# Kernel optimization log

Measured on AMD Instinct MI355X. Metric: run time of the kernel, lower is better.

Reference implementation:

```python
"""Hybrid streaming-encoder trunk.

DEPTH pre-RMSNorm residual layers. Each layer has two sub-layers.
(1) A parallel two-branch token mixer. Both branches read the same normalised input through ONE combined input projection:
  A: chunked softmax attention over a 9-chunk key band (own chunk + 8 previous chunks), with a per-head bias indexed by clipped relative distance.
  B: chunked gated linear attention (GLA) with a low-rank data-dependent key-wise forget gate, per-head RMSNorm and a swish output gate.
  Each branch is projected to D_MODEL width. The two are merged by per-channel sigmoid gates computed from the input, then ONE output projection is applied.
(2) A squared-ReLU MLP.
A final RMSNorm follows the stack.

Input  x : (BATCH, SEQ, D_MODEL) float32
Output   : (BATCH, SEQ, D_MODEL)
"""
import jax
import jax.numpy as jnp
from jax import lax
import numpy as np

D_MODEL = 1024
BATCH = 8
SEQ = 2048
DEPTH = 4

CHUNK = 64
EPS = 1e-6

A_HEADS = 8
A_HEAD_DIM = 64
A_WIDTH = A_HEADS * A_HEAD_DIM
N_PREV_CHUNKS = 8
BAND = (N_PREV_CHUNKS + 1) * CHUNK
REL_CLIP = 128
N_REL = 2 * REL_CLIP + 1

B_HEADS = 4
B_KEY_DIM = 64
B_VAL_DIM = 128
B_KEY_WIDTH = B_HEADS * B_KEY_DIM
B_WIDTH = B_HEADS * B_VAL_DIM
GATE_RANK = 16
GATE_TAU = 16.0

N_BRANCH = 2
BRANCH_WIDTH = 512

D_FF = 4 * D_MODEL

IN_SPLITS = (A_WIDTH, A_WIDTH, A_WIDTH, B_KEY_WIDTH, B_KEY_WIDTH, B_WIDTH, B_WIDTH, GATE_RANK, D_MODEL, D_MODEL)
IN_COLS = 5136


def rmsnorm(x, g):
    xf = x.astype(jnp.float32)
    y = xf * lax.rsqrt(jnp.mean(xf * xf, axis=-1, keepdims=True) + EPS)
    return (y * g.astype(jnp.float32)).astype(x.dtype)


def _rel_index():
    i = np.arange(CHUNK)[:, None]
    kk = np.arange(BAND)[None, :]
    dist = N_PREV_CHUNKS * CHUNK + i - kk
    return (np.clip(dist, -REL_CLIP, REL_CLIP) + REL_CLIP).astype(np.int32)


def band_attention(q, k, v, rel_bias):
    """Chunk-causal banded softmax attention.
    q, k, v: (B, S, H, Dh); rel_bias: (H, N_REL). Returns (B, S, H*Dh)."""
    Bsz, S, H, Dh = q.shape
    n_c = S // CHUNK
    qc = q.reshape(Bsz, n_c, CHUNK, H, Dh)
    pad = ((0, 0), (N_PREV_CHUNKS, 0), (0, 0), (0, 0), (0, 0))
    kp = jnp.pad(k.reshape(Bsz, n_c, CHUNK, H, Dh), pad)
    vp = jnp.pad(v.reshape(Bsz, n_c, CHUNK, H, Dh), pad)
    band_idx = jnp.arange(n_c)[:, None] + jnp.arange(N_PREV_CHUNKS + 1)[None, :]
    kb = kp[:, band_idx].reshape(Bsz, n_c, BAND, H, Dh)
    vb = vp[:, band_idx].reshape(Bsz, n_c, BAND, H, Dh)
    s = jnp.einsum('bcqhd,bckhd->bhcqk', qc, kb).astype(jnp.float32) * (Dh ** -0.5)
    bias = rel_bias.astype(jnp.float32)[:, _rel_index()]
    s = s + bias[:, None, :, :]
    key_chunk = jnp.arange(n_c)[:, None] - N_PREV_CHUNKS + (jnp.arange(BAND) // CHUNK)[None, :]
    valid = key_chunk >= 0
    s = jnp.where(valid[None, None, :, None, :], s, -1e30)
    p = jax.nn.softmax(s, axis=-1).astype(v.dtype)
    o = jnp.einsum('bhcqk,bckhd->bcqhd', p, vb)
    return o.reshape(Bsz, S, H * Dh)


def gla(q, k, v, log_a):
    """Chunked gated linear attention (strictly causal recurrence).
    Recurrence: S_t = diag(a_t) S_{t-1} + k_t^T v_t,  o_t = q_t S_t.
    q, k, log_a: (B, S, H, Dk); v: (B, S, H, Dv). Returns (B, S, H, Dv) float32."""
    f32 = jnp.float32
    Bsz, S, H, Dk = q.shape
    Dv = v.shape[-1]
    n_c = S // CHUNK
    qc = q.reshape(Bsz, n_c, CHUNK, H, Dk).astype(f32) * (Dk ** -0.5)
    kc = k.reshape(Bsz, n_c, CHUNK, H, Dk).astype(f32)
    vc = v.reshape(Bsz, n_c, CHUNK, H, Dv).astype(f32)
    b = jnp.cumsum(log_a.reshape(Bsz, n_c, CHUNK, H, Dk).astype(f32), axis=2)
    b_last = b[:, :, -1]
    q_t = qc * jnp.exp(b)
    k_t = kc * jnp.exp(-b)
    k_end = kc * jnp.exp(b_last[:, :, None] - b)
    att = jnp.einsum('bcihd,bcjhd->bchij', q_t, k_t)
    causal = jnp.tril(jnp.ones((CHUNK, CHUNK), dtype=bool))
    att = jnp.where(causal, att, 0.0)
    o_intra = jnp.einsum('bchij,bcjhv->bcihv', att, vc)
    d_state = jnp.einsum('bcjhd,bcjhv->bchdv', k_end, vc)

    def step(state, inp):
        ds_c, decay_c = inp
        return decay_c[..., None] * state + ds_c, state

    s0 = jnp.zeros((Bsz, H, Dk, Dv), f32)
    _, s_prev = lax.scan(step, s0, (jnp.swapaxes(d_state, 0, 1), jnp.swapaxes(jnp.exp(b_last), 0, 1)))
    s_prev = jnp.swapaxes(s_prev, 0, 1)
    o_inter = jnp.einsum('bcihd,bchdv->bcihv', q_t, s_prev)
    return (o_intra + o_inter).reshape(Bsz, S, H, Dv)


def hybrid_mixer(h, w_in, rel_bias, w_gate_lr, b_gate, gla_norm_g, w_branch, w_out):
    Bsz, S, _ = h.shape
    proj = h @ w_in
    split_at = np.cumsum(np.array(IN_SPLITS))[:-1].tolist()
    qa, ka, va, qb, kb, vb, rb, lrb, ga, gb = jnp.split(proj, split_at, axis=-1)
    y_a = band_attention(qa.reshape(Bsz, S, A_HEADS, A_HEAD_DIM),
                         ka.reshape(Bsz, S, A_HEADS, A_HEAD_DIM),
                         va.reshape(Bsz, S, A_HEADS, A_HEAD_DIM), rel_bias)
    log_a = jax.nn.log_sigmoid((lrb @ w_gate_lr + b_gate).astype(jnp.float32)) / GATE_TAU
    o_b = gla(qb.reshape(Bsz, S, B_HEADS, B_KEY_DIM),
              kb.reshape(Bsz, S, B_HEADS, B_KEY_DIM),
              vb.reshape(Bsz, S, B_HEADS, B_VAL_DIM),
              log_a.reshape(Bsz, S, B_HEADS, B_KEY_DIM))
    o_b = o_b * lax.rsqrt(jnp.mean(o_b * o_b, axis=-1, keepdims=True) + EPS)
    o_b = o_b * gla_norm_g.astype(jnp.float32).reshape(B_HEADS, B_VAL_DIM)
    y_b = (o_b.reshape(Bsz, S, B_WIDTH) * jax.nn.silu(rb.astype(jnp.float32))).astype(h.dtype)
    u_a = y_a @ w_branch[0]
    u_b = y_b @ w_branch[1]
    merged = jax.nn.sigmoid(ga) * u_a + jax.nn.sigmoid(gb) * u_b
    return merged @ w_out


def sqrelu_mlp(h, w_up, w_down):
    return jnp.square(jax.nn.relu(h @ w_up)) @ w_down


def setup_inputs(seed: int = 0) -> dict:
    key = jax.random.key(seed)
    ks = jax.random.split(key, 13)

    def nrm(k, shape, scale):
        return scale * jax.random.normal(k, shape, jnp.float32)

    return {
        "x": nrm(ks[0], (BATCH, SEQ, D_MODEL), 1.0),
        "mix_norm_g": 1.0 + nrm(ks[1], (DEPTH, D_MODEL), 0.02),
        "w_in": nrm(ks[2], (DEPTH, D_MODEL, IN_COLS), D_MODEL ** -0.5),
        "rel_bias": nrm(ks[3], (DEPTH, A_HEADS, N_REL), 0.1),
        "w_gate_lr": nrm(ks[4], (DEPTH, GATE_RANK, B_KEY_WIDTH), GATE_RANK ** -0.5),
        "b_gate": nrm(ks[5], (DEPTH, B_KEY_WIDTH), 0.5),
        "gla_norm_g": 1.0 + nrm(ks[6], (DEPTH, B_WIDTH), 0.02),
        "w_branch": nrm(ks[7], (DEPTH, N_BRANCH, BRANCH_WIDTH, D_MODEL), BRANCH_WIDTH ** -0.5),
        "w_out": nrm(ks[8], (DEPTH, D_MODEL, D_MODEL), D_MODEL ** -0.5),
        "mlp_norm_g": 1.0 + nrm(ks[9], (DEPTH, D_MODEL), 0.02),
        "w_up": nrm(ks[10], (DEPTH, D_MODEL, D_FF), D_MODEL ** -0.5),
        "w_down": nrm(ks[11], (DEPTH, D_FF, D_MODEL), D_FF ** -0.5),
        "final_norm_g": 1.0 + nrm(ks[12], (D_MODEL,), 0.02),
    }


def reference(x, mix_norm_g, w_in, rel_bias, w_gate_lr, b_gate, gla_norm_g, w_branch, w_out,
              mlp_norm_g, w_up, w_down, final_norm_g):
    res = x
    for l in range(DEPTH):
        h = rmsnorm(res, mix_norm_g[l])
        res = res + hybrid_mixer(h, w_in[l], rel_bias[l], w_gate_lr[l], b_gate[l], gla_norm_g[l],
                                 w_branch[l], w_out[l])
        h = rmsnorm(res, mlp_norm_g[l])
        res = res + sqrelu_mlp(h, w_up[l], w_down[l])
    return rmsnorm(res, final_norm_g)
```

## Files before the change

### kernel.hip

```cpp
#include <hip/hip_runtime.h>
#include <cstdio>
#include <cstdint>
#ifndef CFG_BATCH
#define CFG_BATCH 8
#endif
#ifndef CFG_SEQ
#define CFG_SEQ 2048
#endif
constexpr int BATCH = CFG_BATCH, SEQ = CFG_SEQ, DM = 1024, DEPTH = 4, NCH = SEQ / 64, M = BATCH * SEQ;
constexpr int O_QA = 0, O_VB = O_QA + 256 * 512, O_KA = O_VB + 256 * 512, O_VA = O_KA + 256 * 512, O_QB = O_VA + 256 * 512, O_KB = O_QB + 256 * 256, O_RB = O_KB + 256 * 256, O_LA = O_RB + 256 * 512,
              O_GA = O_LA + 256 * 512  , O_GB = O_GA + 256 * 1024, PBE = O_GB + 256 * 1024;
constexpr int LDH = 4096 + 64;
constexpr int NREL = 257, DFF = 4096, INC = 5136, NIN = 5120;
constexpr int NITEM = BATCH * NCH * 4;
constexpr float EPS = 1e-6f, LOG2E = 1.4426950408889634f, LN2 = 0.6931471805599453f;
constexpr int NW = 8, NT = 512;

typedef unsigned short bf16_t;
typedef unsigned u32x2 __attribute__((ext_vector_type(2)));
typedef unsigned u32x4 __attribute__((ext_vector_type(4)));
typedef float f32x2 __attribute__((ext_vector_type(2)));

#ifdef EMU
#define DEV inline
// ... 108 lines not shown
    }
}

struct ConvD { const float* W; bf16_t* WT; const float* gain; float scale; int ldw, K, ldt, k0, n0, gate; };
DEV ConvD conv_decode(const Ptrs& P, int lrest, int lin, int n_rest, int n_in, int it) {
    ConvD d; int r = it, nblk; d.gain = nullptr; d.scale = 1.f; d.gate = 0;
    if (r < n_rest) {
        if (r < 256) { d.W = P.wbr + (size_t)(2 * lrest) * 512 * DM; d.ldw = DM; d.K = 512; nblk = 32; d.WT = P.Wbr_t(); }
        else if (r < 512) { r -= 256; d.W = P.wbr + (size_t)(2 * lrest + 1) * 512 * DM; d.ldw = DM; d.K = 512; nblk = 32; d.WT = P.Wbr_t() + (size_t)DM * 512; }
        else if (r < 1024) { r -= 512; d.W = P.wout + (size_t)lrest * DM * DM; d.ldw = DM; d.K = DM; nblk = 32; d.WT = P.Wo_t(); }
        else if (r < 3072) { r -= 1024; d.W = P.wup + (size_t)lrest * DM * DFF; d.ldw = DFF; d.K = DM; nblk = 128; d.WT = P.Wup_t(); d.gain = P.mlp_g + lrest * DM; }
        else { r -= 3072; d.W = P.wdn + (size_t)lrest * DFF * DM; d.ldw = DM; d.K = DFF; nblk = 32; d.WT = P.Wdn_t(); }
    } else {
        r -= n_rest; const float* W0 = P.w_in + (size_t)lin * DM * INC; d.gain = P.mix_g + lin * DM; d.ldw = INC; d.K = DM; d.W = W0; d.WT = P.Win_t(); nblk = 1;
        if (r >= n_in) { d.gate = 1; r -= n_in; }
        else if (r < 256) { nblk = 16; d.scale = 0.125f * LOG2E; }
        else if (r < 768) { r -= 256; d.W = W0 + 512; nblk = 32; d.WT = P.Win_t() + (size_t)512 * DM; }
        else if (r < 896) { r -= 768; d.W = W0 + 1536; nblk = 8; d.WT = P.Win_t() + (size_t)1536 * DM; d.scale = 0.125f; }
        else if (r < 1536) { r -= 896; d.W = W0 + 1792; nblk = 40; d.WT = P.Win_t() + (size_t)1792 * DM; }
        else { r -= 1536; d.W = W0 + 3088; nblk = 64; d.WT = P.Win_t() + (size_t)3072 * DM; }
    }
    d.ldt = d.K == DFF ? LDH : d.K;
    if (d.gate) { d.k0 = r; d.n0 = 0; } else { d.k0 = 64 * (r / nblk); d.n0 = 32 * (r % nblk); }
    return d;
}
DEV void conv_load(const ConvD& d, f32x4 (&v)[8], int lane) {
    const float* src = d.W + (size_t)(d.k0 + (lane >> 3)) * d.ldw + d.n0 + 4 * (lane & 7);
#pragma unroll
    for (int i = 0; i < 8; ++i) v[i] = NT_LOAD_F4(src + (size_t)(8 * i) * d.ldw);
}
DEV void conv_finish(const ConvD& d, const f32x4 (&v)[8], LAS float* scr, int lane) {
#pragma unroll
    for (int i = 0; i < 8; ++i) { const int kk = 8 * i + (lane >> 3); const float g = d.gain ? d.gain[d.k0 + kk] * d.scale : d.scale; LAS float* s = scr + kk * 33 + 4 * (lane & 7);
        s[0] = v[i][0] * g; s[1] = v[i][1] * g; s[2] = v[i][2] * g; s[3] = v[i][3] * g; }
    WAVE_LDS_SYNC();
    const int c = lane & 7;
#pragma unroll
    for (int j = 0; j < 4; ++j) { const int n = (lane >> 3) + 8 * j; const LAS float* s = scr + (8 * c) * 33 + n;
        u32x4 o; o[0] = cvtpk(s[0 * 33], s[1 * 33]); o[1] = cvtpk(s[2 * 33], s[3 * 33]); o[2] = cvtpk(s[4 * 33], s[5 * 33]); o[3] = cvtpk(s[6 * 33], s[7 * 33]);
        *(u32x4*)(d.WT + (size_t)(d.n0 + n) * d.ldt + d.k0 + 8 * c) = o; }
    WAVE_LDS_SYNC();
}
DEV void conv_lr_item(const float* w_in_l, const float* gain, bf16_t* Wlr_t, int it, int lane) {
#pragma unroll 1
    for (int j = 0; j < 4; ++j) { const int k = it * 256 + j * 64 + lane; const float g = gain[k]; const f32x4* src = (const f32x4*)(w_in_l + (size_t)k * INC + 3072);
#pragma unroll
        for (int q = 0; q < 4; ++q) { const f32x4 v = src[q];
#pragma unroll
            for (int e = 0; e < 4; ++e) Wlr_t[(size_t)(4 * q + e) * DM + k] = (bf16_t)(cvtpk(v[e] * g, 0.f) & 0xffffu); } }
}
DEV void conv_phase(const Ptrs& P, int lrest, int lin, LAS float* scr, int gw, int ngw, int lane) {
    const int n_rest = lrest >= 0 ? 5120 : 0, n_in = lin < DEPTH ? 2560 : 0, total = n_rest + n_in + (lin < DEPTH ? 4 : 0);
    int it = gw; if (it >= total) return;
    ConvD d = conv_decode(P, lrest, lin, n_rest, n_in, it); f32x4 v[8];
    if (!d.gate) conv_load(d, v, lane);
#pragma unroll 1
    for (;;) {
        const int itn = it + ngw; const bool more = itn < total; ConvD dn = d; f32x4 vn[8];
        if (more) { dn = conv_decode(P, lrest, lin, n_rest, n_in, itn); if (!dn.gate) conv_load(dn, vn, lane); }
        if (d.gate) conv_lr_item(d.W, d.gain, P.Wlr_t(), d.k0, lane); else conv_finish(d, v, scr, lane);
        if (!more) break;
        d = dn; it = itn;
#pragma unroll
        for (int i = 0; i < 8; ++i) v[i] = vn[i];
    }
}

constexpr int LR_PART = 0, LR_LRB = 8 * 64 * 16 * 4, LR_END = LR_LRB + 64 * 16 * 4;
DEV void lr_item(const Ptrs& P, int layer, lds_t lds, int bc) {
    int tid_ = threadIdx.x; OPAQUE_V(tid_); const int tid = tid_, lane = tid & 63, w = tid >> 6, l15 = lane & 15, lq = lane >> 4;
    const size_t row0 = (size_t)bc * 64;
    f32x4 acc[4];
#pragma unroll
    for (int m = 0; m < 4; ++m) acc[m] = (f32x4){0.f, 0.f, 0.f, 0.f};
#pragma unroll
    for (int ks = 0; ks < 4; ++ks) { const int k = 128 * w + 32 * ks + 8 * lq;
        const bf16x8 b = *(const bf16x8*)(P.Wlr_t() + (size_t)l15 * DM + k);
#pragma unroll
        for (int m = 0; m < 4; ++m) { const bf16x8 a = *(const bf16x8*)(P.XN + (row0 + 16 * m + l15) * DM + k); acc[m] = MFMA16(a, b, acc[m]); } }
    LAS float* part = (LAS float*)(lds + LR_PART); LAS float* lrb = (LAS float*)(lds + LR_LRB);
#pragma unroll
    for (int m = 0; m < 4; ++m)
#pragma unroll
        for (int r = 0; r < 4; ++r) part[(w * 64 + 16 * m + 4 * lq + r) * 16 + l15] = acc[m][r];
    __syncthreads();
    const unsigned long long* ssq = P.SSQ + (size_t)(2 * layer) * M;
#pragma unroll
    for (int i = 0; i < 2; ++i) { const int o = tid + NT * i, t = o >> 4; float s = 0.f;
#pragma unroll
        for (int ww = 0; ww < 8; ++ww) s += part[ww * 1024 + o];
        lrb[o] = s * ssq_rstd(ssq[row0 + t]); }
    __syncthreads();
    const int l31 = lane & 31, hi = lane >> 5, j = 32 * w + l31;
    bf16x8 bw;
    { float wv[8];
#pragma unroll
      for (int i = 0; i < 8; ++i) wv[i] = P.wglr[(size_t)(layer * 16 + 8 * hi + i) * 256 + j];
      u32x4 u; u[0] = cvtpk(wv[0], wv[1]); u[1] = cvtpk(wv[2], wv[3]); u[2] = cvtpk(wv[4], wv[5]); u[3] = cvtpk(wv[6], wv[7]); bw = __builtin_bit_cast(bf16x8, u); }
    const float bg = P.bgate[layer * 256 + j];
#pragma unroll
    for (int tb = 0; tb < 2; ++tb) {
        const f32x4 a0 = *(const LAS f32x4*)(lrb + (tb * 32 + l31) * 16 + 8 * hi), a1 = *(const LAS f32x4*)(lrb + (tb * 32 + l31) * 16 + 8 * hi + 4);
        const bf16x8 af = __builtin_bit_cast(bf16x8, pack8(a0, a1));
        f32x16 d;
#pragma unroll
        for (int r = 0; r < 16; ++r) d[r] = bg;
        d = MFMA32(af, bw, d);
#pragma unroll
        for (int r = 0; r < 16; ++r) { const float g = d[r];
            P.LA()[pofs(row0 + tb * 32 + crow(r, hi), 256) + j] = (bf16_t)(cvtpk((fminf(g, 0.f) - LOG2F(1.0f + EXP2F(-fabsf(g) * LOG2E)) * LN2) * 0.0625f, 0.f) & 0xffffu); } }
    __syncthreads();
}

template <bool STORE = true> DEV void att_unit(const Ptrs& P, int layer, lds_t lds, int b, int c, int hg) {
    int tid_ = threadIdx.x; OPAQUE_V(tid_); const int tid = tid_, lane = tid & 63, w = tid >> 6, hl = w >> 1, qb = w & 1, l31 = lane & 31, hi = lane >> 5;
    const int h = hg * 4 + hl; const size_t row0 = (size_t)b * SEQ;
    LAS float* bt = (LAS float*)(lds + ATT_BT);
    for (int i = tid; i < 4 * NREL; i += NT) { const int hh = i / NREL, j = i % NREL; bt[hh * 260 + j] = P.relb[(size_t)(layer * 8 + hg * 4 + hh) * NREL + j] * LOG2E; }
    const size_t qrow = row0 + c * 64 + qb * 32 + l31;
    bf16x8 qf[4];
#pragma unroll
    for (int ks = 0; ks < 4; ++ks) qf[ks] = *(const bf16x8*)(P.QA() + pofs(qrow, 512) + h * 64 + ks * 16 + hi * 8);
    f32x16 oT[2];
#pragma unroll
    for (int r = 0; r < 16; ++r) { oT[0][r] = 0.f; oT[1][r] = 0.f; }
    float mrun = -1e30f, lrun = 0.f;
    const int t0 = (c >= 8) ? 0 : 8 - c;
    u32x4 kreg[4], vreg[4];
    const unsigned gofs = (unsigned)((tid >> 5) * 512 + hg * 256 + (tid & 31) * 8), lkofs = (unsigned)((tid >> 5) * ATT_KSTR + (tid & 31) * 16), lvofs = (unsigned)((tid >> 5) * ATT_VSTR + (tid & 31) * 16);
#define ATT_LOAD(t) do { const bf16_t* kb_ = P.KA() + pofs(row0 + (size_t)(c - 8 + (t)) * 64, 512); const bf16_t* vb_ = kb_ + (O_VA - O_KA); _Pragma("unroll") for (int i = 0; i < 4; ++i) { \
        kreg[i] = *(const u32x4*)(kb_ + gofs + i * 16 * 512); vreg[i] = *(const u32x4*)(vb_ + gofs + i * 16 * 512); } } while (0)
#define ATT_STORE(buf) do { const lds_t kd_ = lds + ATT_K0 + (buf) * ATT_KT + lkofs, vd_ = lds + ATT_V0 + (buf) * ATT_VT + lvofs; _Pragma("unroll") for (int i = 0; i < 4; ++i) { \
        *(LAS u32x4*)(kd_ + i * 16 * ATT_KSTR) = kreg[i]; *(LAS u32x4*)(vd_ + i * 16 * ATT_VSTR) = vreg[i]; } } while (0)
    ATT_LOAD(t0); ATT_STORE(0);
    __syncthreads();
    for (int t = t0; t <= 8; ++t) {
        const int buf = (t - t0) & 1;
        if (t < 8) ATT_LOAD(t + 1);
        const lds_t Kb = lds + ATT_K0 + buf * ATT_KT + hl * 128, Vb = lds + ATT_V0 + buf * ATT_VT + hl * 128;
        f32x16 s[2];
#pragma unroll
        for (int kb2 = 0; kb2 < 2; ++kb2) { f32x16 acc;
#pragma unroll
            for (int r = 0; r < 16; ++r) acc[r] = 0.f;
#pragma unroll
            for (int ks = 0; ks < 4; ++ks) { const bf16x8 a = *(const LAS bf16x8*)(Kb + (kb2 * 32 + l31) * ATT_KSTR + (ks * 16 + hi * 8) * 2); acc = MFMA32(a, qf[ks], acc); }
            s[kb2] = acc; }
        const LAS float* bth = bt + hl * 260;
        float c0 = 0.f;
        if (t <= 5) c0 = bth[256];
        else { const int base = 512 + qb * 32 + l31 - t * 64;
#pragma unroll
            for (int kb2 = 0; kb2 < 2; ++kb2)
#pragma unroll
                for (int r = 0; r < 16; ++r) { int d = base - (kb2 * 32 + crow(r, hi)); d = d > 128 ? 128 : d; const float bv = bth[d + 128]; ADD_INPLACE(s[kb2][r], bv); } }
        float mx = s[0][0];
#pragma unroll
        for (int r = 0; r < 16; ++r) { mx = fmaxf(mx, s[0][r]); mx = fmaxf(mx, s[1][r]); }
        mx = fmaxf(mx, SHFL_XOR(mx, 32)) + c0;
        const bool up = mx > mrun + 8.0f;
        if (WAVE_ANY(up)) { const float mnew = up ? mx : mrun, alpha = EXP2F(mrun - mnew); mrun = mnew; lrun *= alpha;
#pragma unroll
            for (int r = 0; r < 16; ++r) { oT[0][r] *= alpha; oT[1][r] *= alpha; } }
        const f32x2 sh = {c0 - mrun, c0 - mrun}; f32x2 ps = {0.f, 0.f};
#pragma unroll
        for (int kb2 = 0; kb2 < 2; ++kb2)
#pragma unroll
            for (int r = 0; r < 16; r += 2) { const f32x2 v = (f32x2){s[kb2][r], s[kb2][r + 1]} + sh; const f32x2 e = {EXP2F(v[0]), EXP2F(v[1])}; s[kb2][r] = e[0]; s[kb2][r + 1] = e[1]; ps += e; }
        lrun += ps[0] + ps[1];
        bf16x8 pf[2][2];
#pragma unroll
        for (int kb2 = 0; kb2 < 2; ++kb2)
#pragma unroll
            for (int s2 = 0; s2 < 2; ++s2) { u32x4 u;
#pragma unroll
                for (int j = 0; j < 4; ++j) u[j] = cvtpk(s[kb2][8 * s2 + 2 * j], s[kb2][8 * s2 + 2 * j + 1]);
                pf[kb2][s2] = __builtin_bit_cast(bf16x8, u); }
#pragma unroll
        for (int db = 0; db < 2; ++db)
#pragma unroll
            for (int kb2 = 0; kb2 < 2; ++kb2)
#pragma unroll
                for (int s2 = 0; s2 < 2; ++s2) { const int keyb = kb2 * 32 + s2 * 16 + 4 * hi + ((lane & 15) >> 2), colb = db * 32 + 16 * ((lane >> 4) & 1) + 4 * (lane & 3);
                    const s16x4 lo = TR_READ(Vb + keyb * ATT_VSTR + colb * 2), h4 = TR_READ(Vb + (keyb + 8) * ATT_VSTR + colb * 2);
                    const bf16x8 a = {lo[0], lo[1], lo[2], lo[3], h4[0], h4[1], h4[2], h4[3]};
                    oT[db] = MFMA32(a, pf[kb2][s2], oT[db]); }
        if (t < 8) ATT_STORE(buf ^ 1);
        __syncthreads();
    }
#undef ATT_LOAD
#undef ATT_STORE
    const float inv = RCPF(lrun + SHFL_XOR(lrun, 32));
    bf16_t* yp = P.QA() + pofs(qrow, 512) + h * 64;
#pragma unroll
    for (int db = 0; db < 2; ++db)
#pragma unroll
        for (int g4 = 0; g4 < 4; ++g4) { u32x2 o; o[0] = cvtpk(oT[db][4 * g4] * inv, oT[db][4 * g4 + 1] * inv); o[1] = cvtpk(oT[db][4 * g4 + 2] * inv, oT[db][4 * g4 + 3] * inv);
            if (STORE) *(u32x2*)(yp + db * 32 + 8 * g4 + 4 * hi) = o; }
}

constexpr int NSC = NCH / 4, NUNIT = BATCH * 4 * NSC;
constexpr int GA_SET = 64 * G1_QSTR * 2 + 64 * G1_ESTR + 64 * G1_VSTR;
constexpr int GA_QT = 0, GA_KT = GA_QT + 64 * G1_QSTR, GA_KE = GA_KT + 64 * G1_QSTR, GA_V = GA_KE + 64 * G1_ESTR;
constexpr int GA_ST = 2 * GA_SET, GA_STSZ = 128 * G1_QSTR, GA_TOT = GA_ST + 2 * GA_STSZ, GA_DEC = GA_TOT + 2 * 8 * 64 * 4, GA_END = GA_DEC + 2 * 256;
template <bool STORE = true> DEV void gla_a_unit(const Ptrs& P, lds_t lds, int u) {
    int tid_ = threadIdx.x; OPAQUE_V(tid_); const int tid = tid_, lane = tid & 63, w = tid >> 6, l31 = lane & 31, hi = lane >> 5;
    const int sc = u % NSC, bh = u / NSC, h = bh & 3, b = bh >> 2;
    const int dvb = w >> 1, ib = w & 1;
    const int tt = lane & 7, db = lane >> 3, tk = 8 * w + tt;
    float dstart[8];
#pragma unroll
    for (int i = 0; i < 8; ++i) dstart[i] = 1.f;
    f32x16 st;
#pragma unroll
    for (int r = 0; r < 16; ++r) st[r] = 0.f;
    u32x4 la[4], qr[4], kr[4], vreg[4][2];
    bf16_t* const pan = P.proj + (size_t)(b * (SEQ / 256) + sc) * PBE;
    const unsigned eofs = (unsigned)(tk * 256 + h * 64 + 8 * db), vofs = (unsigned)((tid >> 4) * 512 + h * 128 + (tid & 15) * 8);
#pragma unroll
    for (int j = 0; j < 4; ++j) {
        la[j] = *(const u32x4*)(pan + O_LA + eofs + j * 64 * 256);
        qr[j] = *(const u32x4*)(pan + O_QB + eofs + j * 64 * 256); kr[j] = *(const u32x4*)(pan + O_KB + eofs + j * 64 * 256);
#pragma unroll
        for (int i = 0; i < 2; ++i) vreg[j][i] = *(const u32x4*)(pan + O_VB + vofs + (j * 64 + i * 32) * 512); }
    float mk[16];
#pragma unroll
    for (int r = 0; r < 16; ++r) mk[r] = crow(r, hi) > l31 ? 0.f : 1.f;
    const int colbV = dvb * 32 + 16 * ((lane >> 4) & 1) + 4 * (lane & 3), colbK = ib * 32 + 16 * ((lane >> 4) & 1) + 4 * (lane & 3);
    const float m1 = tt >= 1 ? 1.f : 0.f, m2 = tt >= 2 ? 1.f : 0.f, m4 = tt >= 4 ? 1.f : 0.f;
    const int grp = lane & ~7;
#pragma unroll
    for (int j = 0; j < 4; ++j) {
        const size_t row0 = ((size_t)b * NCH + 4 * sc + j) * 64; const size_t item = ((size_t)b * NCH + 4 * sc + j) * 4 + h;
        const lds_t S = lds + (j & 1) * GA_SET;
        LAS float* tot = (LAS float*)(lds + GA_TOT + (j & 1) * 2048); LAS float* dec = (LAS float*)(lds + GA_DEC + (j & 1) * 256);
        float lc[8];
        { f32x4 l0, l1; unpack8(la[j], l0, l1);
#pragma unroll
          for (int i = 0; i < 4; ++i) { lc[i] = l0[i]; lc[4 + i] = l1[i]; } }
#pragma unroll
        for (int i = 0; i < 8; ++i) lc[i] = fmaf(DPP_SHR_F(lc[i], 1), m1, lc[i]);
#pragma unroll
        for (int i = 0; i < 8; ++i) lc[i] = fmaf(DPP_SHR_F(lc[i], 2), m2, lc[i]);
#pragma unroll
        for (int i = 0; i < 8; ++i) lc[i] = fmaf(DPP_SHR_F(lc[i], 4), m4, lc[i]);
        if (tt == 7) { *(LAS f32x4*)(tot + w * 64 + 8 * db) = (f32x4){lc[0], lc[1], lc[2], lc[3]}; *(LAS f32x4*)(tot + w * 64 + 8 * db + 4) = (f32x4){lc[4], lc[5], lc[6], lc[7]}; }
#pragma unroll
        for (int i = 0; i < 2; ++i) { const int pc = tid + NT * i, row = pc >> 4, ch = pc & 15; *(LAS u32x4*)(S + GA_V + row * G1_VSTR + ch * 16) = vreg[j][i]; }
        __syncthreads();
        float off1 = 0.f, tot1 = 0.f;
#pragma unroll
// ... 436 lines not shown
struct XcdBarrier {
    unsigned* bar; unsigned x;
    volatile LAS unsigned* st;
};

__device__ __forceinline__ XcdBarrier xcd_barrier_post(unsigned* bar, volatile LAS unsigned* st) {
    XcdBarrier b; b.bar = bar; b.x = xb_xcc_id(); b.st = st;
    if (threadIdx.x == 0) (void)xb_add(&bar[XB_XCNT(b.x)], 1u);
    return b;
}
__device__ __forceinline__ void xcd_barrier_complete(unsigned* bar, unsigned x, unsigned& nloc, unsigned& nx) {
    const unsigned G = gridDim.x * gridDim.y * gridDim.z;
    unsigned sum, cnt, mine, sp = 0u;
    for (;;) {
        sum = 0u; cnt = 0u; mine = 0u;
#pragma unroll
        for (unsigned j = 0; j < 16; ++j) { const unsigned c = xb_ld(&bar[XB_XCNT(j)]); sum += c; cnt += (c > 0u) ? 1u : 0u; mine = (j == x) ? c : mine; }
        if (sum == G) break;
        __builtin_amdgcn_s_sleep(1);
        if ((++sp & 255u) == 0u) { if (xb_ld(&bar[XB_TMO])) break; if (sp > XB_SPIN_CAP) { atomicAdd(&bar[XB_TMO], 1u); break; } }
    }
    nloc = mine > 0u ? mine : 1u; nx = cnt > 0u ? cnt : 1u;
}

__device__ __forceinline__ void xcd_barrier(const XcdBarrier& b) {
    asm volatile("s_waitcnt vmcnt(0)" ::: "memory");
    __syncthreads();
    if (threadIdx.x == 0) {
        unsigned* bar = b.bar;
        __builtin_amdgcn_s_waitcnt(0);
        unsigned nloc = b.st[0], nx = b.st[1];
        if (nloc == 0u) { xcd_barrier_complete(bar, b.x, nloc, nx); b.st[0] = nloc; b.st[1] = nx; }
        const unsigned old = xb_add(&bar[XB_XSUB(b.x)], 1u);
        const unsigned gen = old / nloc;
        if (old + 1u == (gen + 1u) * nloc) {
            __builtin_amdgcn_fence(__ATOMIC_RELEASE, "agent");
            asm volatile("s_waitcnt vmcnt(0)" ::: "memory");
            const unsigned og = xb_add(&bar[XB_TOP], 1u);
            const unsigned tg = og / nx;
            if (og + 1u == (tg + 1u) * nx) xb_add(&bar[XB_TOPGEN], 1u);
            else XB_SPIN(xb_ld(&bar[XB_TOPGEN]) == tg, bar);
            __builtin_amdgcn_fence(__ATOMIC_ACQUIRE, "agent");
            xb_add(&bar[XB_XGEN(b.x)], 1u);
            asm volatile("s_waitcnt vmcnt(0)" ::: "memory");
        } else {
            XB_SPIN(xb_ld(&bar[XB_XGEN(b.x)]) == gen, bar);
            __builtin_amdgcn_fence(__ATOMIC_ACQUIRE, "agent");
            asm volatile("s_waitcnt vmcnt(0)" ::: "memory");
        }
    }
    __syncthreads();
}

__device__ __forceinline__ void xcd_barrier_arrive(const XcdBarrier& b) {
    asm volatile("s_waitcnt vmcnt(0)" ::: "memory");
    __syncthreads();
    if (threadIdx.x == 0) {
        unsigned* bar = b.bar;
        __builtin_amdgcn_s_waitcnt(0);
        unsigned nloc = b.st[0], nx = b.st[1];
        if (nloc == 0u) { xcd_barrier_complete(bar, b.x, nloc, nx); b.st[0] = nloc; b.st[1] = nx; }
        const unsigned old = xb_add(&bar[XB_XSUB(b.x)], 1u);
        const unsigned gen = old / nloc;
        if (old + 1u == (gen + 1u) * nloc) {
            __builtin_amdgcn_fence(__ATOMIC_RELEASE, "agent");
            asm volatile("s_waitcnt vmcnt(0)" ::: "memory");
            const unsigned og = xb_add(&bar[XB_TOP], 1u);
            const unsigned tg = og / nx;
            if (og + 1u == (tg + 1u) * nx) xb_add(&bar[XB_TOPGEN], 1u);
            b.st[2] = 1u; b.st[3] = tg;
        } else { b.st[2] = 0u; b.st[3] = gen; }
    }
}
__device__ __forceinline__ void xcd_barrier_wait(const XcdBarrier& b) {
    if (threadIdx.x == 0) {
        unsigned* bar = b.bar; const unsigned g = b.st[3];
        if (b.st[2]) { XB_SPIN(xb_ld(&bar[XB_TOPGEN]) == g, bar); __builtin_amdgcn_fence(__ATOMIC_ACQUIRE, "agent"); xb_add(&bar[XB_XGEN(b.x)], 1u); asm volatile("s_waitcnt vmcnt(0)" ::: "memory"); }
        else { XB_SPIN(xb_ld(&bar[XB_XGEN(b.x)]) == g, bar); __builtin_amdgcn_fence(__ATOMIC_ACQUIRE, "agent"); asm volatile("s_waitcnt vmcnt(0)" ::: "memory"); }
    }
    __syncthreads();
}

__device__ __forceinline__ void quad_barrier(unsigned* cnt, unsigned* tmo, unsigned same_xcd) {
    asm volatile("s_waitcnt vmcnt(0)" ::: "memory");
    __syncthreads();
    if (threadIdx.x == 0) {
        if (!same_xcd) { __builtin_amdgcn_fence(__ATOMIC_RELEASE, "agent"); asm volatile("s_waitcnt vmcnt(0)" ::: "memory"); }
        const unsigned old = xb_add(cnt, 1u);
        const unsigned target = (old / 4u + 1u) * 4u;
        XB_SPIN(xb_ld(cnt) < target, tmo);
        __builtin_amdgcn_fence(__ATOMIC_ACQUIRE, "agent");
        asm volatile("s_waitcnt vmcnt(0)" ::: "memory");
    }
    __syncthreads();
}

__device__ __forceinline__ void group_barrier(unsigned* cnt, unsigned* tmo, unsigned same, unsigned n) {
    asm volatile("s_waitcnt vmcnt(0)" ::: "memory");
    __syncthreads();
    if (threadIdx.x == 0) {
        if (!same) { __builtin_amdgcn_fence(__ATOMIC_RELEASE, "agent"); asm volatile("s_waitcnt vmcnt(0)" ::: "memory"); }
        const unsigned old = xb_add(cnt, 1u);
        const unsigned target = (old / n + 1u) * n;
        XB_SPIN(xb_ld(cnt) < target, tmo);
        __builtin_amdgcn_fence(__ATOMIC_ACQUIRE, "agent");
        asm volatile("s_waitcnt vmcnt(0)" ::: "memory");
    }
    __syncthreads();
}
__device__ __forceinline__ void group_arrive(unsigned* cnt, unsigned same, unsigned n, volatile LAS unsigned* st) {
    asm volatile("s_waitcnt vmcnt(0)" ::: "memory");
    __syncthreads();
    if (threadIdx.x == 0) {
        if (!same) { __builtin_amdgcn_fence(__ATOMIC_RELEASE, "agent"); asm volatile("s_waitcnt vmcnt(0)" ::: "memory"); }
        const unsigned old = xb_add(cnt, 1u);
        st[0] = (old / n + 1u) * n;
    }
}
__device__ __forceinline__ void group_wait(unsigned* cnt, unsigned* tmo, volatile LAS unsigned* st) {
    if (threadIdx.x == 0) {
        const unsigned target = st[0];
        XB_SPIN(xb_ld(cnt) < target, tmo);
        __builtin_amdgcn_fence(__ATOMIC_ACQUIRE, "agent");
        asm volatile("s_waitcnt vmcnt(0)" ::: "memory");
    }
    __syncthreads();
}
#ifndef CFG_ALIGN
#define CFG_ALIGN true
#endif
#ifndef CFG_ALIGN1
#define CFG_ALIGN1 true
#endif
#ifndef CFG_SP2
#define CFG_SP2 true
#endif
#ifndef PROBE_MASK
#define PROBE_MASK 0
#endif
constexpr size_t MiB = 1u << 20;
constexpr size_t WS_CTL = 0, CTL_ZERO_BYTES = 3 * MiB, WS_SSQ = 1 * MiB, WS_WLR = 2 * MiB + 512 * 1024;
constexpr size_t WS_WIN = 3 * MiB, WS_WBR = 14 * MiB, WS_WO = 16 * MiB, WS_WUP = 18 * MiB, WS_WDN = 26 * MiB;
constexpr size_t WS_XN = 35 * MiB, WS_PROJ = 67 * MiB, WS_DSS = 243 * MiB, WS_DT = 251 * MiB, WS_OI = 259 * MiB, WS_END = 291 * MiB;
static_assert(WS_WIN - WS_WLR == WOF_IN * 2 && WS_WBR - WS_WLR == WOF_BR * 2 && WS_WO - WS_WLR == WOF_O * 2 && WS_WUP - WS_WLR == WOF_UP * 2 && WS_WDN - WS_WLR == WOF_DN * 2, "weight offsets");
static_assert((size_t)NIN * DM * 2 <= WS_WBR - WS_WIN && (size_t)M * DM * 2 <= WS_PROJ - WS_XN && (size_t)(M / 256) * PBE * 2 <= WS_DSS - WS_PROJ && 256 * LDH <= PBE && (size_t)NUNIT * 8192 * 2 <= WS_DT - WS_DSS && (size_t)NUNIT * 64 * 4 <= WS_OI - WS_DT && (size_t)NITEM * 8192 * 4 <= WS_END - WS_OI && (size_t)9 * M * 8 <= 2 * MiB && WS_WDN + (size_t)DM * LDH * 2 <= WS_XN, "d_ws map");
constexpr int CW_BAR = 4096;
constexpr int CW_QUAD = 16384, CW_XCC = 32768, CW_BATCH = 24576;
constexpr int RS_OFF = 131072;
constexpr int RING_BYTES = 147456, MISC_OFF = RING_BYTES + 320, LDS_BYTES = RING_BYTES + 1024;
static_assert(ATT_END <= RING_BYTES && GA_END <= RING_BYTES && GB_END <= RING_BYTES && LR_END <= RING_BYTES && pg8::STAGE_BYTES <= RING_BYTES && NW * CONV_SCR <= RING_BYTES, "LDS map");

struct MergeOrder {
    pg8::StaticOrder so;
    __device__ __forceinline__ bool next(int i, pg8::Unit& u) const { pg8::Unit v; if (!so.next(i >> 1, v)) return false; const int br = i & 1; u.pm = v.pm + br * (M / 256); u.pn = v.pn + br * 4; return true; }
    __device__ __forceinline__ void a_ready(const pg8::Unit&) const {}
    __device__ __forceinline__ void done(const pg8::Unit&) const {}
};

__device__ __forceinline__ int lane_id() { int l; asm volatile("v_mbcnt_lo_u32_b32 %0, -1, 0\n\tv_mbcnt_hi_u32_b32 %0, -1, %0" : "=v"(l)); return l; }
struct Args { const float* in[13]; float* out; unsigned char* ws; };

__global__ void __launch_bounds__(NT, 2) mega_fwd(Args a) {
    extern __shared__ __attribute__((aligned(16))) unsigned char lds_raw[];
    LAS unsigned char* lds = (LAS unsigned char*)lds_raw;
    const int tid0 = threadIdx.x, lane0 = tid0 & 63, wave = __builtin_amdgcn_readfirstlane(tid0 >> 6);
    const int G = gridDim.x, bx0 = blockIdx.x, vcu0 = (G % 8 == 0) ? (bx0 % 8) * (G / 8) + bx0 / 8 : bx0;
    const int ngw = G * NW;
    for (int u = tid0; u < (LDS_BYTES - RING_BYTES) / 4; u += NT) ((LAS unsigned*)(lds + RING_BYTES))[u] = 0u;
    __syncthreads();
    unsigned char* ws = a.ws;
    Ptrs P;
    P.x = a.in[0]; P.mix_g = a.in[1]; P.w_in = a.in[2]; P.relb = a.in[3]; P.wglr = a.in[4]; P.bgate = a.in[5]; P.gng = a.in[6]; P.wbr = a.in[7]; P.wout = a.in[8]; P.mlp_g = a.in[9]; P.wup = a.in[10]; P.wdn = a.in[11]; P.fin_g = a.in[12];
    P.res = a.out;
    P.wts = (bf16_t*)(ws + WS_WLR); P.XN = (bf16_t*)(ws + WS_XN); P.proj = (bf16_t*)(ws + WS_PROJ);
    P.DSS = (bf16_t*)(ws + WS_DSS); P.DT = (float*)(ws + WS_DT); P.OI = (float*)(ws + WS_OI); P.SSQ = (unsigned long long*)(ws + WS_SSQ);
    XcdBarrier bar = xcd_barrier_post((unsigned*)(ws + WS_CTL) + CW_BAR, (volatile LAS unsigned*)(lds + MISC_OFF) + 8);
    LAS float* scr = (LAS float*)(lds + wave * CONV_SCR);
    unsigned* ctlw = (unsigned*)(ws + WS_CTL);
    const int pm0 = 8 * (bx0 % 8) + (bx0 / 8) % 8, pn0 = bx0 / 64;
    const bool quad_ok = (G == 256);
    if (tid0 == 0) __hip_atomic_store(ctlw + CW_XCC + bx0, bar.x + 1u, __ATOMIC_RELAXED, __HIP_MEMORY_SCOPE_AGENT);
    volatile LAS unsigned* qflag = (volatile LAS unsigned*)(lds + MISC_OFF) + 16;

    if (PROBE_MASK & 128) phase_x0(P, vcu0 * NW + wave, ngw, lane0);
    phase_x0(P, vcu0 * NW + wave, ngw, lane0);
    conv_phase(P, -1, 0, scr, vcu0 * NW + wave, ngw, lane0);
    xcd_barrier(bar);
    if (tid0 == 0) { unsigned same = quad_ok ? 1u : 0u; const unsigned me = __hip_atomic_load(ctlw + CW_XCC + bx0, __ATOMIC_RELAXED, __HIP_MEMORY_SCOPE_AGENT);
        for (int q = 0; q < 4; ++q) if (__hip_atomic_load(ctlw + CW_XCC + (bx0 % 64) + 64 * q, __ATOMIC_RELAXED, __HIP_MEMORY_SCOPE_AGENT) != me) same = 0u;
        unsigned sameb = quad_ok ? 1u : 0u;
        for (int q = 0; q < 32; ++q) if (__hip_atomic_load(ctlw + CW_XCC + (bx0 % 8) + 8 * q, __ATOMIC_RELAXED, __HIP_MEMORY_SCOPE_AGENT) != me) sameb = 0u;
        qflag[0] = same; qflag[1] = sameb; }
    __syncthreads();
    const unsigned same_xcd = qflag[0], same_batch = qflag[1];
    unsigned* bcnt = ctlw + CW_BATCH + 64 * (bx0 % 8);
    volatile LAS unsigned* bst = (volatile LAS unsigned*)(lds + MISC_OFF) + 20;
    unsigned* qcnt = ctlw + CW_QUAD + 64 * pm0; unsigned* qtmo = (unsigned*)(ws + WS_CTL) + CW_BAR;
#define SEAM(q) do { if ((q) && quad_ok) quad_barrier(qcnt, qtmo, same_xcd); else xcd_barrier(bar); } while (0)
#pragma unroll 1
    for (int l = 0; l < DEPTH; ++l) {
        int bx = bx0, vcu = vcu0, lane = lane_id(), pm = pm0, pn = pn0; OPAQUE_S(bx); OPAQUE_S(vcu); OPAQUE_V(lane); OPAQUE_S(pm); OPAQUE_S(pn);
        const int gw = vcu * NW + wave;
        {
            if (quad_ok) { if (PROBE_MASK & 8192) lr_item(P, l, lds, 4 * pm + pn); lr_item(P, l, lds, 4 * pm + pn); }
            else for (int u = vcu; u < BATCH * NCH; u += G) lr_item(P, l, lds, u);
            pg8::Gemm g{P.XN, P.Win_t(), M, NIN, DM, DM, DM, (size_t)256 * DM * 2, 1 << 30, 0}; pg8::StaticOrder S; S.init(M, NIN, G, bx);
            pg8::Unit u0; S.next(0, u0); LAS float* rsl = (LAS float*)(lds + RS_OFF);
            int tid1 = wave * 64 + lane_id(); OPAQUE_V(tid1);
            if (tid1 < 256) rsl[tid1] = ssq_rstd(P.SSQ[(size_t)(2 * l) * M + u0.pm * 256 + tid1]);
            __syncthreads();
            EpiIn E{P, P.SSQ + (size_t)(2 * l) * M, rsl, u0.pm};
            if (PROBE_MASK & 1) { pg8::gemm_phase<EpiIn, pg8::StaticOrder, CFG_ALIGN, CFG_SP2>(lds, g, S, E); __syncthreads(); }
            pg8::gemm_phase<EpiIn, pg8::StaticOrder, CFG_ALIGN, CFG_SP2>(lds, g, S, E);
        }
        if (quad_ok) { xcd_barrier_arrive(bar); group_barrier(bcnt, qtmo, same_batch, 32u); }
        else xcd_barrier(bar);
        {
            if (quad_ok) { if (PROBE_MASK & 2) gla_a_unit<false>(P, lds, (((pm >> 3) * 4 + pn) * NSC) + (pm & 7)); gla_a_unit(P, lds, (((pm >> 3) * 4 + pn) * NSC) + (pm & 7)); }
            else for (int u = vcu; u < NUNIT; u += G) gla_a_unit(P, lds, u);
            if (quad_ok) xcd_barrier_wait(bar);
            if (PROBE_MASK & 8) conv_phase(P, l, l + 1, scr, gw, ngw, lane);
            conv_phase(P, l, l + 1, scr, gw, ngw, lane);
            xcd_barrier_arrive(bar);
            if (quad_ok) { for (int hg = 0; hg < 2; ++hg) { if (PROBE_MASK & 4) att_unit<false>(P, l, lds, pm >> 3, 4 * (pm & 7) + pn, hg); att_unit(P, l, lds, pm >> 3, 4 * (pm & 7) + pn, hg); } }
            else for (int u = vcu; u < BATCH * NCH * 2; u += G) { const int c = u % NCH, bh = u / NCH; att_unit(P, l, lds, bh >> 1, c, bh & 1); }
            xcd_barrier_wait(bar);
            if (quad_ok) group_arrive(bcnt, same_batch, 32u, bst); else xcd_barrier_arrive(bar);
            if (quad_ok) { if (PROBE_MASK & 16) gla_b_unit(P, l, lds, (((pm >> 3) * 4 + pn) * NSC) + (pm & 7)); gla_b_unit(P, l, lds, (((pm >> 3) * 4 + pn) * NSC) + (pm & 7)); }
            else for (int u = vcu; u < NUNIT; u += G) gla_b_unit(P, l, lds, u);
            if (quad_ok) group_wait(bcnt, qtmo, bst); else xcd_barrier_wait(bar);
        }
        SEAM(1);
        {
            pg8::Gemm g{P.QA(), P.Wbr_t(), 2 * M, 2048, 512, 512, 512, (size_t)PBE * 2, M / 256, (size_t)(O_VB - O_QA) * 2};     MergeOrder S; S.so.init(M, DM, G, bx);
            EpiMerge E{P};
            if (PROBE_MASK & 32) { pg8::gemm_phase<EpiMerge, MergeOrder, CFG_ALIGN, CFG_SP2>(lds, g, S, E); __syncthreads(); }
            pg8::gemm_phase<EpiMerge, MergeOrder, CFG_ALIGN, CFG_SP2>(lds, g, S, E);
        }
        SEAM(1);
        {
            pg8::Gemm g{P.MERGED(), P.Wo_t(), M, DM, DM, DM, DM, (size_t)PBE * 2, 1 << 30, 0}; pg8::StaticOrder S; S.init(M, DM, G, bx);
            EpiRes E{P, P.SSQ + (size_t)(2 * l + 1) * M};
            pg8::gemm_phase<EpiRes, pg8::StaticOrder, CFG_ALIGN1, CFG_SP2>(lds, g, S, E);
        }
        SEAM(1);
        {
            pg8::Gemm g{P.XN, P.Wup_t(), M, DFF, DM, DM, DM, (size_t)256 * DM * 2, 1 << 30, 0}; pg8::StaticOrder S; S.init(M, DFF, G, bx);
            pg8::Unit u0; S.next(0, u0); LAS float* rsl = (LAS float*)(lds + RS_OFF);
            int tid5 = wave * 64 + lane_id(); OPAQUE_V(tid5);
            if (tid5 < 256) rsl[tid5] = ssq_rstd(P.SSQ[(size_t)(2 * l + 1) * M + u0.pm * 256 + tid5]);
            __syncthreads();
            EpiUp E{P, P.SSQ + (size_t)(2 * l + 1) * M, rsl, u0.pm};
            if (PROBE_MASK & 64) { pg8::gemm_phase<EpiUp, pg8::StaticOrder, CFG_ALIGN, CFG_SP2>(lds, g, S, E); __syncthreads(); }
            pg8::gemm_phase<EpiUp, pg8::StaticOrder, CFG_ALIGN, CFG_SP2>(lds, g, S, E);
        }
        SEAM(1);
        {
            pg8::Gemm g{P.HID(), P.Wdn_t(), M, DM, DFF, LDH, LDH, (size_t)PBE * 2, 1 << 30, 0}; pg8::StaticOrder S; S.init(M, DM, G, bx);
            EpiRes E{P, P.SSQ + (size_t)(2 * l + 2) * M};
            pg8::gemm_phase<EpiRes, pg8::StaticOrder, CFG_ALIGN1, CFG_SP2>(lds, g, S, E);
        }
        SEAM(1);
    }
    int lane_f = lane_id(), pmf = pm0; OPAQUE_V(lane_f); OPAQUE_S(pmf);
    if (quad_ok) phase_final(P, pmf * 256 + pn0 * 64 + wave, pmf * 256 + pn0 * 64 + 64, NW, lane_f);
    else phase_final(P, vcu0 * NW + wave, M, ngw, lane_f);
#undef SEAM
}

extern "C" void kernel_launch(void* const* d_in, const int* in_sizes, int n_in, void* d_out, int out_size, void* d_ws, size_t ws_size, hipStream_t stream) {
    static int grid = 0;
    if (grid == 0) {
        if (n_in != 13 || out_size != M * DM || ws_size < WS_END) { fprintf(stderr, "kernel_launch: unexpected shapes (n_in %d, out %d, ws %zu < %zu)\n", n_in, out_size, ws_size, (size_t)WS_END); grid = -1; return; }
        int dev = 0, cus = 0, per_cu = 0;
        if (hipGetDevice(&dev) != hipSuccess || hipDeviceGetAttribute(&cus, hipDeviceAttributeMultiprocessorCount, dev) != hipSuccess) { grid = -1; return; }
        if (hipFuncSetAttribute((const void*)mega_fwd, hipFuncAttributeMaxDynamicSharedMemorySize, LDS_BYTES) != hipSuccess) { fprintf(stderr, "kernel_launch: hipFuncSetAttribute failed\n"); grid = -1; return; }
        if (hipOccupancyMaxActiveBlocksPerMultiprocessor(&per_cu, (const void*)mega_fwd, NT, LDS_BYTES) != hipSuccess || per_cu < 1) fprintf(stderr, "kernel_launch: occupancy query says %d blocks/CU\n", per_cu);
        (void)hipGetLastError();
        grid = cus;
    }
    if (grid < 0) return;
    (void)hipMemsetAsync((char*)d_ws + WS_CTL, 0, CTL_ZERO_BYTES, stream);
    Args a{};
// ... 5 lines not shown
```

Baseline: 2.142 ms.

## Deepen conv prefetch, coalesce stores, reorder input GEMM units, drop barrier fences

Several unrelated tweaks land together in the persistent megakernel. Conversion now prefetches two items ahead instead of one. The gate output packs bf16 pairs across lanes with a shuffle to write 32-bit words. Attention output is staged through LDS so global stores are 16-byte coalesced rows. The input-projection GEMM visits its units in a custom order that depends on the quad position. Acquire and release fences are skipped on some barriers that were judged not to need them. The aim is less memory-store inefficiency and synchronisation overhead. The risks are memory-ordering bugs from the removed fences, plus extra LDS syncs and register pressure.

```diff
diff --git a/kernel.hip b/kernel.hip
--- a/kernel.hip
+++ b/kernel.hip
@@ -184,17 +184,19 @@
 DEV void conv_phase(const Ptrs& P, int lrest, int lin, LAS float* scr, int gw, int ngw, int lane) {
     const int n_rest = lrest >= 0 ? 5120 : 0, n_in = lin < DEPTH ? 2560 : 0, total = n_rest + n_in + (lin < DEPTH ? 4 : 0);
     int it = gw; if (it >= total) return;
-    ConvD d = conv_decode(P, lrest, lin, n_rest, n_in, it); f32x4 v[8];
-    if (!d.gate) conv_load(d, v, lane);
+    ConvD d0 = conv_decode(P, lrest, lin, n_rest, n_in, it), d1 = d0; f32x4 v0[8], v1[8];
+    if (!d0.gate) conv_load(d0, v0, lane);
+    bool have1 = it + ngw < total;
+    if (have1) { d1 = conv_decode(P, lrest, lin, n_rest, n_in, it + ngw); if (!d1.gate) conv_load(d1, v1, lane); }
 #pragma unroll 1
     for (;;) {
-        const int itn = it + ngw; const bool more = itn < total; ConvD dn = d; f32x4 vn[8];
-        if (more) { dn = conv_decode(P, lrest, lin, n_rest, n_in, itn); if (!dn.gate) conv_load(dn, vn, lane); }
-        if (d.gate) conv_lr_item(d.W, d.gain, P.Wlr_t(), d.k0, lane); else conv_finish(d, v, scr, lane);
-        if (!more) break;
-        d = dn; it = itn;
-#pragma unroll
-        for (int i = 0; i < 8; ++i) v[i] = vn[i];
+        const int it2 = it + 2 * ngw; const bool have2 = have1 && it2 < total; ConvD d2 = d1; f32x4 v2[8];
+        if (have2) { d2 = conv_decode(P, lrest, lin, n_rest, n_in, it2); if (!d2.gate) conv_load(d2, v2, lane); }
+        if (d0.gate) conv_lr_item(d0.W, d0.gain, P.Wlr_t(), d0.k0, lane); else conv_finish(d0, v0, scr, lane);
+        if (!have1) break;
+        d0 = d1; d1 = d2; it += ngw; have1 = have2;
+#pragma unroll
+        for (int i = 0; i < 8; ++i) { v0[i] = v1[i]; v1[i] = v2[i]; }
     }
 }
 
@@ -239,8 +241,12 @@
         for (int r = 0; r < 16; ++r) d[r] = bg;
         d = MFMA32(af, bw, d);
 #pragma unroll
-        for (int r = 0; r < 16; ++r) { const float g = d[r];
-            P.LA()[pofs(row0 + tb * 32 + crow(r, hi), 256) + j] = (bf16_t)(cvtpk((fminf(g, 0.f) - LOG2F(1.0f + EXP2F(-fabsf(g) * LOG2E)) * LN2) * 0.0625f, 0.f) & 0xffffu); } }
+        for (int r = 0; r < 16; r += 2) { float x[2];
+#pragma unroll
+            for (int e = 0; e < 2; ++e) { const float g = d[r + e]; x[e] = (fminf(g, 0.f) - LOG2F(1.0f + EXP2F(-fabsf(g) * LOG2E)) * LN2) * 0.0625f; }
+            const int odd = lane & 1; const float got = SHFL_XOR(odd ? x[0] : x[1], 1);
+            const unsigned pk = odd ? cvtpk(got, x[1]) : cvtpk(x[0], got);
+            *(unsigned*)(P.LA() + pofs(row0 + tb * 32 + crow(r, hi) + odd, 256) + j - odd) = pk; } }
     __syncthreads();
 }
 
@@ -323,12 +329,18 @@
 #undef ATT_LOAD
 #undef ATT_STORE
     const float inv = RCPF(lrun + SHFL_XOR(lrun, 32));
-    bf16_t* yp = P.QA() + pofs(qrow, 512) + h * 64;
-#pragma unroll
-    for (int db = 0; db < 2; ++db)
-#pragma unroll
-        for (int g4 = 0; g4 < 4; ++g4) { u32x2 o; o[0] = cvtpk(oT[db][4 * g4] * inv, oT[db][4 * g4 + 1] * inv); o[1] = cvtpk(oT[db][4 * g4 + 2] * inv, oT[db][4 * g4 + 3] * inv);
-            if (STORE) *(u32x2*)(yp + db * 32 + 8 * g4 + 4 * hi) = o; }
+    { const lds_t yt = lds + ATT_K0 + (qb * 32 + l31) * ATT_KSTR + (hl * 64 + 4 * hi) * 2;
+#pragma unroll
+      for (int db = 0; db < 2; ++db)
+#pragma unroll
+          for (int g4 = 0; g4 < 4; ++g4) { u32x2 o; o[0] = cvtpk(oT[db][4 * g4] * inv, oT[db][4 * g4 + 1] * inv); o[1] = cvtpk(oT[db][4 * g4 + 2] * inv, oT[db][4 * g4 + 3] * inv);
+              *(LAS u32x2*)(yt + (db * 32 + 8 * g4) * 2) = o; } }
+    __syncthreads();
+    if (STORE) {
+#pragma unroll
+        for (int i = 0; i < 4; ++i) { const int p = tid + NT * i, row = p >> 5, ch = p & 31;
+            *(u32x4*)(P.QA() + pofs(row0 + c * 64 + row, 512) + hg * 256 + ch * 8) = *(const LAS u32x4*)(lds + ATT_K0 + row * ATT_KSTR + ch * 16); } }
+    __syncthreads();
 }
 
 constexpr int NSC = NCH / 4, NUNIT = BATCH * 4 * NSC;
@@ -871,7 +883,7 @@
     __syncthreads();
 }
 
-__device__ __forceinline__ void xcd_barrier_arrive(const XcdBarrier& b) {
+__device__ __forceinline__ void xcd_barrier_arrive(const XcdBarrier& b, bool publish = true) {
     asm volatile("s_waitcnt vmcnt(0)" ::: "memory");
     __syncthreads();
     if (threadIdx.x == 0) {
@@ -882,8 +894,7 @@
         const unsigned old = xb_add(&bar[XB_XSUB(b.x)], 1u);
         const unsigned gen = old / nloc;
         if (old + 1u == (gen + 1u) * nloc) {
-            __builtin_amdgcn_fence(__ATOMIC_RELEASE, "agent");
-            asm volatile("s_waitcnt vmcnt(0)" ::: "memory");
+            if (publish) { __builtin_amdgcn_fence(__ATOMIC_RELEASE, "agent"); asm volatile("s_waitcnt vmcnt(0)" ::: "memory"); }
             const unsigned og = xb_add(&bar[XB_TOP], 1u);
             const unsigned tg = og / nx;
             if (og + 1u == (tg + 1u) * nx) xb_add(&bar[XB_TOPGEN], 1u);
@@ -891,11 +902,11 @@
         } else { b.st[2] = 0u; b.st[3] = gen; }
     }
 }
-__device__ __forceinline__ void xcd_barrier_wait(const XcdBarrier& b) {
+__device__ __forceinline__ void xcd_barrier_wait(const XcdBarrier& b, bool acq = true) {
     if (threadIdx.x == 0) {
         unsigned* bar = b.bar; const unsigned g = b.st[3];
-        if (b.st[2]) { XB_SPIN(xb_ld(&bar[XB_TOPGEN]) == g, bar); __builtin_amdgcn_fence(__ATOMIC_ACQUIRE, "agent"); xb_add(&bar[XB_XGEN(b.x)], 1u); asm volatile("s_waitcnt vmcnt(0)" ::: "memory"); }
-        else { XB_SPIN(xb_ld(&bar[XB_XGEN(b.x)]) == g, bar); __builtin_amdgcn_fence(__ATOMIC_ACQUIRE, "agent"); asm volatile("s_waitcnt vmcnt(0)" ::: "memory"); }
+        if (b.st[2]) { XB_SPIN(xb_ld(&bar[XB_TOPGEN]) == g, bar); if (acq) __builtin_amdgcn_fence(__ATOMIC_ACQUIRE, "agent"); xb_add(&bar[XB_XGEN(b.x)], 1u); asm volatile("s_waitcnt vmcnt(0)" ::: "memory"); }
+        else { XB_SPIN(xb_ld(&bar[XB_XGEN(b.x)]) == g, bar); if (acq) { __builtin_amdgcn_fence(__ATOMIC_ACQUIRE, "agent"); asm volatile("s_waitcnt vmcnt(0)" ::: "memory"); } }
     }
     __syncthreads();
 }
@@ -936,12 +947,11 @@
         st[0] = (old / n + 1u) * n;
     }
 }
-__device__ __forceinline__ void group_wait(unsigned* cnt, unsigned* tmo, volatile LAS unsigned* st) {
+__device__ __forceinline__ void group_wait(unsigned* cnt, unsigned* tmo, volatile LAS unsigned* st, bool acq = true) {
     if (threadIdx.x == 0) {
         const unsigned target = st[0];
         XB_SPIN(xb_ld(cnt) < target, tmo);
-        __builtin_amdgcn_fence(__ATOMIC_ACQUIRE, "agent");
-        asm volatile("s_waitcnt vmcnt(0)" ::: "memory");
+        if (acq) { __builtin_amdgcn_fence(__ATOMIC_ACQUIRE, "agent"); asm volatile("s_waitcnt vmcnt(0)" ::: "memory"); }
     }
     __syncthreads();
 }
@@ -969,6 +979,12 @@
 constexpr int RING_BYTES = 147456, MISC_OFF = RING_BYTES + 320, LDS_BYTES = RING_BYTES + 1024;
 static_assert(ATT_END <= RING_BYTES && GA_END <= RING_BYTES && GB_END <= RING_BYTES && LR_END <= RING_BYTES && pg8::STAGE_BYTES <= RING_BYTES && NW * CONV_SCR <= RING_BYTES, "LDS map");
 
+struct InOrder {
+    pg8::StaticOrder so; int late, ident;
+    __device__ __forceinline__ bool next(int i, pg8::Unit& u) const { if (ident) return so.next(i, u); if (i >= 5) return false; const int r = i == 0 ? 3 : i == 1 ? 4 : i == 2 ? 0 : (i == 3 ? (late ? 2 : 1) : (late ? 1 : 2)); return so.next(r, u); }
+    __device__ __forceinline__ void a_ready(const pg8::Unit&) const {}
+    __device__ __forceinline__ void done(const pg8::Unit&) const {}
+};
 struct MergeOrder {
     pg8::StaticOrder so;
     __device__ __forceinline__ bool next(int i, pg8::Unit& u) const { pg8::Unit v; if (!so.next(i >> 1, v)) return false; const int br = i & 1; u.pm = v.pm + br * (M / 256); u.pn = v.pn + br * 4; return true; }
@@ -1023,21 +1039,20 @@
         {
             if (quad_ok) { if (PROBE_MASK & 8192) lr_item(P, l, lds, 4 * pm + pn); lr_item(P, l, lds, 4 * pm + pn); }
             else for (int u = vcu; u < BATCH * NCH; u += G) lr_item(P, l, lds, u);
-            pg8::Gemm g{P.XN, P.Win_t(), M, NIN, DM, DM, DM, (size_t)256 * DM * 2, 1 << 30, 0}; pg8::StaticOrder S; S.init(M, NIN, G, bx);
-            pg8::Unit u0; S.next(0, u0); LAS float* rsl = (LAS float*)(lds + RS_OFF);
+            pg8::Gemm g{P.XN, P.Win_t(), M, NIN, DM, DM, DM, (size_t)256 * DM * 2, 1 << 30, 0}; InOrder S; S.so.init(M, NIN, G, bx); S.late = pn >= 2; S.ident = quad_ok ? 0 : 1;
+            pg8::Unit u0; S.so.next(0, u0); LAS float* rsl = (LAS float*)(lds + RS_OFF);
             int tid1 = wave * 64 + lane_id(); OPAQUE_V(tid1);
             if (tid1 < 256) rsl[tid1] = ssq_rstd(P.SSQ[(size_t)(2 * l) * M + u0.pm * 256 + tid1]);
             __syncthreads();
             EpiIn E{P, P.SSQ + (size_t)(2 * l) * M, rsl, u0.pm};
-            if (PROBE_MASK & 1) { pg8::gemm_phase<EpiIn, pg8::StaticOrder, CFG_ALIGN, CFG_SP2>(lds, g, S, E); __syncthreads(); }
-            pg8::gemm_phase<EpiIn, pg8::StaticOrder, CFG_ALIGN, CFG_SP2>(lds, g, S, E);
+            pg8::gemm_phase<EpiIn, InOrder, CFG_ALIGN, CFG_SP2>(lds, g, S, E);
         }
-        if (quad_ok) { xcd_barrier_arrive(bar); group_barrier(bcnt, qtmo, same_batch, 32u); }
+        if (quad_ok) { xcd_barrier_arrive(bar, same_batch == 0u); group_barrier(bcnt, qtmo, same_batch, 32u); }
         else xcd_barrier(bar);
         {
             if (quad_ok) { if (PROBE_MASK & 2) gla_a_unit<false>(P, lds, (((pm >> 3) * 4 + pn) * NSC) + (pm & 7)); gla_a_unit(P, lds, (((pm >> 3) * 4 + pn) * NSC) + (pm & 7)); }
             else for (int u = vcu; u < NUNIT; u += G) gla_a_unit(P, lds, u);
-            if (quad_ok) xcd_barrier_wait(bar);
+            if (quad_ok) xcd_barrier_wait(bar, false);
             if (PROBE_MASK & 8) conv_phase(P, l, l + 1, scr, gw, ngw, lane);
             conv_phase(P, l, l + 1, scr, gw, ngw, lane);
             xcd_barrier_arrive(bar);
@@ -1047,7 +1062,7 @@
             if (quad_ok) group_arrive(bcnt, same_batch, 32u, bst); else xcd_barrier_arrive(bar);
             if (quad_ok) { if (PROBE_MASK & 16) gla_b_unit(P, l, lds, (((pm >> 3) * 4 + pn) * NSC) + (pm & 7)); gla_b_unit(P, l, lds, (((pm >> 3) * 4 + pn) * NSC) + (pm & 7)); }
             else for (int u = vcu; u < NUNIT; u += G) gla_b_unit(P, l, lds, u);
-            if (quad_ok) group_wait(bcnt, qtmo, bst); else xcd_barrier_wait(bar);
+            if (quad_ok) group_wait(bcnt, qtmo, bst, false); else xcd_barrier_wait(bar);
         }
         SEAM(1);
         {
```

Result: no change. 2.131 ms, median of 3 (-0.5%).
